# Kernel tuning notes

Hardware: AMD Instinct MI355X
Metric: run time of the kernel (lower is better)

The kernel has to match this reference:

```python
"""Hybrid diffusion / flow-matching backbone layer over latent tokens with a context prefix.

Each trunk layer has two pre-norm residual sub-layers, both adaLN-modulated (shift, scale, gate
from SiLU(cond) through a per-layer linear map):
  1. parallel token mixers on one combined input projection:
       - bidirectional HGRN2 gated linear recurrence (state expansion, per-layer forget lower bound,
         chunkwise form); each latent scan starts from its direction's final context state
       - FNet Fourier mixing: real part of the 2-D DFT over (positions, group channels), 4 groups
     each branch projected to D_MODEL, merged by per-channel sigmoid gates, then one output projection
  2. PEER product-key retrieval of single-neuron experts.
Context tokens use the same weights, are modulated by c_ctx and only read context tokens.
A final RMSNorm is applied to the latent stream.

Inputs : x (BATCH, SEQ, D_MODEL), c (BATCH, D_MODEL), ctx (BATCH, CTX_LEN, D_MODEL), c_ctx (D_MODEL,)
         plus per-layer parameters (see setup_inputs).
Output : latent stream (BATCH, SEQ, D_MODEL).
"""
import jax, jax.numpy as jnp
from jax import lax

D_MODEL = 1024
BATCH = 8
SEQ = 4096
DEPTH = 1

CTX_LEN = 256
EPS = 1e-6
HG_HEADS = 4
HG_DK = 128
HG_DV = 128
HG_WIDTH = HG_HEADS * HG_DK
CHUNK = 64
FT_GROUPS = 4
FT_GROUP_W = 128
FT_WIDTH = FT_GROUPS * FT_GROUP_W
IN_COLS = 5 * HG_WIDTH + FT_WIDTH + 2 * D_MODEL
SPLIT_POINTS = (HG_WIDTH, 2 * HG_WIDTH, 3 * HG_WIDTH, 4 * HG_WIDTH, 5 * HG_WIDTH,
                5 * HG_WIDTH + FT_WIDTH, 5 * HG_WIDTH + FT_WIDTH + D_MODEL)
PEER_HEADS = 8
PEER_NKEYS = 128
PEER_EXPERTS = PEER_NKEYS * PEER_NKEYS
PEER_DKEY = 256
PEER_TOPK = 16
PEER_TOKEN_BLOCK = 128


def _rmsnorm(x, g):
    x32 = x.astype(jnp.float32)
    y = x32 * lax.rsqrt(jnp.mean(x32 * x32, axis=-1, keepdims=True) + EPS)
    return y.astype(x.dtype) * g


def _modulate(x, g, shift, scale):
    return _rmsnorm(x, g) * (1.0 + scale) + shift


def _heads(t, n_heads):
    b, l, _ = t.shape
    return t.reshape(b, l, n_heads, -1).transpose(0, 2, 1, 3)


def _flip(t):
    return jnp.flip(t, axis=2)


def _forget(z, lb):
    return lb + (1.0 - lb) * jax.nn.sigmoid(_heads(z, HG_HEADS).astype(jnp.float32))


def _hgrn2_scan(q, f, v, s0):
    """HGRN2 recurrence S_t = diag(f_t) S_{t-1} + (1 - f_t) i_t^T, o_t = S_t^T q_t, chunkwise.
    q, f: (B, H, L, DK); v: (B, H, L, DV); s0: (B, H, DK, DV). Returns o (B,H,L,DV) f32, final state."""
    b_, h_, l_, dk = q.shape
    n = l_ // CHUNK
    f32 = jnp.float32
    rs = lambda t: t.reshape(b_, h_, n, CHUNK, t.shape[-1])
    q32 = rs(q.astype(f32) * (dk ** -0.5))
    logf = rs(jnp.log(f))
    k = rs(1.0 - f)
    v32 = rs(v.astype(f32))
    b = jnp.cumsum(logf, axis=3)
    b_mid = b[:, :, :, CHUNK // 2 - 1:CHUNK // 2, :]
    b_last = b[:, :, :, -1:, :]
    a = jnp.einsum('bhnik,bhnjk->bhnij', q32 * jnp.exp(b - b_mid), k * jnp.exp(b_mid - b))
    mask = jnp.tril(jnp.ones((CHUNK, CHUNK), dtype=bool))
    a = jnp.where(mask, a, 0.0)
    o_intra = jnp.einsum('bhnij,bhnjv->bhniv', a, v32)
    q_dec = q32 * jnp.exp(b)
    k_dec = k * jnp.exp(b_last - b)
    decay = jnp.exp(b_last[:, :, :, 0, :])

    def step(s, xs):
        qd, kd, vc, dc = xs
        o = jnp.einsum('bhck,bhkv->bhcv', qd, s)
        s = dc[..., None] * s + jnp.einsum('bhck,bhcv->bhkv', kd, vc)
        return s, o

    xs = (jnp.moveaxis(q_dec, 2, 0), jnp.moveaxis(k_dec, 2, 0),
          jnp.moveaxis(v32, 2, 0), jnp.moveaxis(decay, 2, 0))
    s_final, o_inter = lax.scan(step, s0.astype(f32), xs)
    o = o_intra + jnp.moveaxis(o_inter, 0, 2)
    return o.reshape(b_, h_, l_, -1), s_final


def _hgrn2_final_state(f, v):
    """Final HGRN2 state of a scan from zero state: sum_s diag(prod_{r>s} f_r)(1 - f_s) v_s^T."""
    b = jnp.cumsum(jnp.log(f), axis=2)
    k_dec = (1.0 - f) * jnp.exp(b[:, :, -1:, :] - b)
    return jnp.einsum('bhlk,bhlv->bhkv', k_dec, v.astype(jnp.float32))


def _fourier(t):
    """Real part of the 2-D DFT over (positions, group channels) for each channel group."""
    b_, l_, _ = t.shape
    t32 = t.astype(jnp.float32).reshape(b_, l_, FT_GROUPS, FT_GROUP_W)
    y = jnp.fft.fftn(t32, axes=(1, 3), norm='ortho').real
    return y.reshape(b_, l_, FT_WIDTH).astype(t.dtype)


def _merge(o_hg, zg, zft, zgh, zgf, hg_norm_g, w_hg_out, w_ft_out, w_out):
    """Branch outputs -> D_MODEL each, per-channel sigmoid gates, single output projection."""
    dt = zg.dtype
    o = o_hg * lax.rsqrt(jnp.mean(o_hg * o_hg, axis=-1, keepdims=True) + EPS) * hg_norm_g[:, None, :]
    b_, h_, l_, dv = o.shape
    o = o.transpose(0, 2, 1, 3).reshape(b_, l_, h_ * dv).astype(dt) * jax.nn.silu(zg)
    y_hg = o @ w_hg_out
    y_ft = _fourier(zft) @ w_ft_out
    y = jax.nn.sigmoid(zgh) * y_hg + jax.nn.sigmoid(zgf) * y_ft
    return y @ w_out


def _peer(u, w_q, sub_keys, u_tab, v_tab):
    """PEER: 8 heads, product keys (2 x 128 sub-keys), top-16 per half, top-16 of 256, softmax."""
    b_, l_, d = u.shape
    xt = u.reshape(-1, PEER_TOKEN_BLOCK, d)

    def block(xb):
        t = xb.shape[0]
        q = (xb @ w_q).reshape(t, PEER_HEADS, 2, PEER_DKEY // 2)
        s = jnp.einsum('thpk,hpnk->thpn', q, sub_keys).astype(jnp.float32)
        sv, si = lax.top_k(s, PEER_TOPK)
        cand = sv[:, :, 0, :, None] + sv[:, :, 1, None, :]
        cidx = si[:, :, 0, :, None] * PEER_NKEYS + si[:, :, 1, None, :]
        cv, ci = lax.top_k(cand.reshape(t, PEER_HEADS, PEER_TOPK * PEER_TOPK), PEER_TOPK)
        eidx = jnp.take_along_axis(cidx.reshape(t, PEER_HEADS, PEER_TOPK * PEER_TOPK), ci, axis=-1)
        gates = jax.nn.softmax(cv, axis=-1)
        ue = jnp.take(u_tab, eidx, axis=0)
        act = jax.nn.gelu(jnp.einsum('thkd,td->thk', ue, xb), approximate=False)
        ve = jnp.take(v_tab, eidx, axis=0)
        w = (gates * act.astype(jnp.float32)).astype(v_tab.dtype)
        return jnp.einsum('thk,thkd->td', w, ve)

    return lax.map(block, xt).reshape(b_, l_, d)


def setup_inputs(seed: int = 0) -> dict:
    key = jax.random.key(seed)
    ks = jax.random.split(key, 20)
    nrm = lambda k, shape, s: jax.random.normal(k, shape, jnp.float32) * s
    return {
        "x": nrm(ks[0], (BATCH, SEQ, D_MODEL), 1.0),
        "c": nrm(ks[1], (BATCH, D_MODEL), 1.0),
        "ctx": nrm(ks[2], (BATCH, CTX_LEN, D_MODEL), 1.0),
        "c_ctx": nrm(ks[3], (D_MODEL,), 1.0),
        "w_ada": nrm(ks[4], (DEPTH, D_MODEL, 6 * D_MODEL), 0.5 * D_MODEL ** -0.5),
        "b_ada": nrm(ks[5], (DEPTH, 6 * D_MODEL), 0.02),
        "norm_mix_g": 1.0 + nrm(ks[6], (DEPTH, D_MODEL), 0.02),
        "norm_ffn_g": 1.0 + nrm(ks[7], (DEPTH, D_MODEL), 0.02),
        "w_in": nrm(ks[8], (DEPTH, D_MODEL, IN_COLS), D_MODEL ** -0.5),
        "hg_lb_f": nrm(ks[9], (DEPTH + 1, HG_WIDTH), 0.1),
        "hg_lb_b": nrm(ks[10], (DEPTH + 1, HG_WIDTH), 0.1),
        "hg_norm_g": 1.0 + nrm(ks[11], (DEPTH, HG_HEADS, HG_DV), 0.02),
        "w_hg_out": nrm(ks[12], (DEPTH, HG_WIDTH, D_MODEL), HG_WIDTH ** -0.5),
        "w_ft_out": nrm(ks[13], (DEPTH, FT_WIDTH, D_MODEL), FT_WIDTH ** -0.5),
        "w_out": nrm(ks[14], (DEPTH, D_MODEL, D_MODEL), D_MODEL ** -0.5),
        "peer_w_q": nrm(ks[15], (DEPTH, D_MODEL, PEER_HEADS * PEER_DKEY), D_MODEL ** -0.5),
        "peer_sub_keys": nrm(ks[16], (DEPTH, PEER_HEADS, 2, PEER_NKEYS, PEER_DKEY // 2), (PEER_DKEY // 2) ** -0.5),
        "peer_u": nrm(ks[17], (DEPTH, PEER_EXPERTS, D_MODEL), D_MODEL ** -0.5),
        "peer_v": nrm(ks[18], (DEPTH, PEER_EXPERTS, D_MODEL), PEER_HEADS ** -0.5),
        "final_norm_g": 1.0 + nrm(ks[19], (D_MODEL,), 0.02),
    }


def reference(x, c, ctx, c_ctx, w_ada, b_ada, norm_mix_g, norm_ffn_g, w_in, hg_lb_f, hg_lb_b,
              hg_norm_g, w_hg_out, w_ft_out, w_out, peer_w_q, peer_sub_keys, peer_u, peer_v,
              final_norm_g):
    lb_f_all = jnp.cumsum(jax.nn.softmax(hg_lb_f.astype(jnp.float32), axis=0), axis=0)
    lb_b_all = jnp.cumsum(jax.nn.softmax(hg_lb_b.astype(jnp.float32), axis=0), axis=0)
    h, hc = x, ctx
    for l in range(DEPTH):
        lb_f = lb_f_all[l].reshape(HG_HEADS, 1, HG_DK)
        lb_b = lb_b_all[l].reshape(HG_HEADS, 1, HG_DK)
        mod = jax.nn.silu(c) @ w_ada[l] + b_ada[l]
        sh1, sc1, g1, sh2, sc2, g2 = jnp.split(mod[:, None, :], 6, axis=-1)
        modc = jax.nn.silu(c_ctx) @ w_ada[l] + b_ada[l]
        sh1c, sc1c, g1c, sh2c, sc2c, g2c = jnp.split(modc, 6)

        uc = _modulate(hc, norm_mix_g[l], sh1c, sc1c)
        if l < DEPTH - 1:
            qc, ffc, fbc, ic, gc, ftc, ghc, gfc = jnp.split(uc @ w_in[l], SPLIT_POINTS, axis=-1)
            ffc, fbc = _forget(ffc, lb_f), _forget(fbc, lb_b)
            vc, qch = _heads(ic, HG_HEADS), _heads(qc, HG_HEADS)
            zeros = jnp.zeros((hc.shape[0], HG_HEADS, HG_DK, HG_DV), jnp.float32)
            oc_f, s_f = _hgrn2_scan(qch, ffc, vc, zeros)
            oc_b, s_b = _hgrn2_scan(_flip(qch), _flip(fbc), _flip(vc), zeros)
            hc = hc + g1c * _merge(oc_f + _flip(oc_b), gc, ftc, ghc, gfc,
                                   hg_norm_g[l], w_hg_out[l], w_ft_out[l], w_out[l])
            hc = hc + g2c * _peer(_modulate(hc, norm_ffn_g[l], sh2c, sc2c),
                                  peer_w_q[l], peer_sub_keys[l], peer_u[l], peer_v[l])
        else:
            ffc, fbc, ic = jnp.split(uc @ w_in[l][:, HG_WIDTH:4 * HG_WIDTH], 3, axis=-1)
            vc = _heads(ic, HG_HEADS)
            s_f = _hgrn2_final_state(_forget(ffc, lb_f), vc)
            s_b = _hgrn2_final_state(_flip(_forget(fbc, lb_b)), _flip(vc))

        u = _modulate(h, norm_mix_g[l], sh1, sc1)
        q, ff, fb, i, g, ft, gh, gf = jnp.split(u @ w_in[l], SPLIT_POINTS, axis=-1)
        qh, vh = _heads(q, HG_HEADS), _heads(i, HG_HEADS)
        o_f, _ = _hgrn2_scan(qh, _forget(ff, lb_f), vh, s_f)
        o_b, _ = _hgrn2_scan(_flip(qh), _flip(_forget(fb, lb_b)), _flip(vh), s_b)
        h = h + g1 * _merge(o_f + _flip(o_b), g, ft, gh, gf,
                            hg_norm_g[l], w_hg_out[l], w_ft_out[l], w_out[l])
        h = h + g2 * _peer(_modulate(h, norm_ffn_g[l], sh2, sc2),
                           peer_w_q[l], peer_sub_keys[l], peer_u[l], peer_v[l])
    return _rmsnorm(h, final_norm_g)
```

## Files before the change

### kernel.hip

```cpp
#include <hip/hip_runtime.h>
#include <hip/hip_cooperative_groups.h>
#include <cstdio>
#include <cstdint>
namespace cg = cooperative_groups;
#define LAS __attribute__((address_space(3)))
namespace pg8 {
#define PG8_LAS __attribute__((address_space(3)))
typedef _Float16 f16x8 __attribute__((ext_vector_type(8)));
typedef float f32x4 __attribute__((ext_vector_type(4)));
typedef unsigned u32x4 __attribute__((ext_vector_type(4)));
typedef unsigned u32x2 __attribute__((ext_vector_type(2)));
constexpr int BM = 256, BK = 64, HALF = 128, HTB = HALF * BK * 2, STAGE_BYTES = 8 * HTB, NXCD = 8, WGM = 8;

__host__ __device__ __forceinline__ int lds_byte(int r, int c) { const int st = (r >> 4) * 2 + (c >> 5), rr = r & 15, cc = c & 31, ob = rr * 64 + cc * 2; return st * 1024 + (ob ^ (((ob >> 9) & 1) << 5)); }
__host__ __device__ __forceinline__ void stage_rc(int b, int& R, int& C) { const int st = b / 1024, sb = b % 1024, swz = sb ^ (((sb >> 9) & 1) << 5); R = (st >> 1) * 16 + swz / 64; C = (st & 1) * 32 + (swz % 64) / 2; }
__host__ __device__ __forceinline__ int perm32(int rho) { const int n = rho >> 4, i = rho & 15; return 8 * (i >> 2) + 4 * n + (i & 3); }

struct Unit { int pm, pn; };
struct Gemm { const void* A; const void* Bt; int lda, ldb, K; };

struct TileOrder {
    int nM, nN, nwg, G, c, rep;
    __device__ void init(int nM_, int nN_, int G_, int c_, int rep_ = 1) { nM = nM_; nN = nN_; nwg = nM * nN; G = G_; c = c_; rep = rep_; }
    __device__ bool map(long L, Unit& u) const {
// ... 158 lines not shown
            const unsigned tg = og / nx;
            if (og + 1u == (tg + 1u) * nx) xb_add(&bar[XB_TOPGEN], 1u);
            else XB_SPIN(xb_ld(&bar[XB_TOPGEN]) == tg, bar);
            __builtin_amdgcn_fence(__ATOMIC_ACQUIRE, "agent");
            xb_add(&bar[XB_XGEN(b.x)], 1u);
            asm volatile("s_waitcnt vmcnt(0)" ::: "memory");
        } else {
            XB_SPIN(xb_ld(&bar[XB_XGEN(b.x)]) == gen, bar);
            __builtin_amdgcn_fence(__ATOMIC_ACQUIRE, "agent");
            asm volatile("s_waitcnt vmcnt(0)" ::: "memory");
        }
    }
    __syncthreads();
}

typedef _Float16 h16;
typedef h16 h16x2 __attribute__((ext_vector_type(2)));
typedef h16 h16x4 __attribute__((ext_vector_type(4)));
typedef h16 h16x8 __attribute__((ext_vector_type(8)));
typedef float f32x4 __attribute__((ext_vector_type(4)));
typedef float f32x2 __attribute__((ext_vector_type(2)));
typedef unsigned u32x4 __attribute__((ext_vector_type(4)));
typedef unsigned u32x2 __attribute__((ext_vector_type(2)));

constexpr int D = 1024, NB = 8, SEQ = 4096, T = NB * SEQ, LC = 256, TC = NB * LC, TALL = T + TC;
constexpr int NTHREADS = 512;
constexpr int LDS_BYTES = 136 * 1024;
constexpr float EPS = 1e-6f;
constexpr size_t MiB = (size_t)1 << 20;
constexpr size_t OFF_CTL = 0;
constexpr size_t OFF_MOD = 64 * 1024;
constexpr size_t OFF_LB = 320 * 1024;
constexpr size_t OFF_WA = 1 * MiB;
constexpr size_t OFF_WG = 6 * MiB;
constexpr size_t OFF_WF = 10 * MiB;
constexpr size_t OFF_WHG = 12 * MiB;
constexpr size_t OFF_WFT = 13 * MiB;
constexpr size_t OFF_WOUT = 14 * MiB;
constexpr size_t OFF_WS = 16 * MiB;
constexpr size_t OFF_UALL = 20 * MiB;
constexpr size_t OFF_OF = 88 * MiB;
constexpr size_t OFF_OB = 120 * MiB;
constexpr size_t OFF_FTT = 152 * MiB;
constexpr size_t OFF_Q = 216 * MiB;
constexpr size_t OFF_LF = 248 * MiB;
constexpr size_t OFF_LBK = 282 * MiB;
constexpr size_t OFF_V = 316 * MiB;
constexpr size_t OFF_G = 350 * MiB;
constexpr size_t OFF_Y1 = 382 * MiB;
constexpr size_t OFF_DFT256 = 512 * 1024;
constexpr size_t OFF_YFT = 446 * MiB;
constexpr size_t OFF_USTATE = 446 * MiB;
constexpr size_t OFF_DLOG = 460 * MiB;
constexpr size_t WS_NEED = 478 * MiB;
constexpr size_t OFF_GH = 216 * MiB;
constexpr size_t OFF_GF = 280 * MiB;
constexpr size_t OFF_Y = 152 * MiB;
constexpr size_t OFF_U2 = 20 * MiB;
constexpr size_t OFF_TU = 88 * MiB;
constexpr size_t OFF_TV = 104 * MiB;
constexpr size_t OFF_QX = 120 * MiB;
constexpr size_t OFF_SU = 204 * MiB;
constexpr size_t OFF_SV = 204 * MiB + 65536;
constexpr size_t OFF_SX = 205 * MiB;
constexpr size_t OFF_SC = 216 * MiB;
constexpr size_t OFF_EIDX = 152 * MiB;
constexpr size_t OFF_GATE = 168 * MiB;
constexpr size_t OFF_W = 184 * MiB;
constexpr size_t OFF_PSS = 200 * MiB;
constexpr size_t OFF_PACT = 216 * MiB;
constexpr size_t OFF_H2 = 216 * MiB;
constexpr int CTL_RANK = 4096;
constexpr size_t CTL_ZERO_BYTES = 32 * 1024;

struct Params { const float* in[20]; float* out; unsigned char* ws; int ph_lo, ph_hi; };

__device__ __forceinline__ unsigned pk2(float a, float b) { h16x2 v = {(h16)a, (h16)b}; return __builtin_bit_cast(unsigned, v); }
__device__ __forceinline__ float wave_sum(float v) {
#pragma unroll
    for (int o = 32; o >= 1; o >>= 1) v += __shfl_xor(v, o);
    return v; }
__device__ __forceinline__ float sigmoidf_(float z) { return 1.0f / (1.0f + __expf(-z)); }

constexpr int N_MOD = 96, N_LB = 1, N_TRA = 640, N_TRG = 512, N_TRHG = 128, N_TRFT = 128, N_TROUT = 256, N_WF = 128, N_WSF = 256, N_DFT = 1;
constexpr int P0_TOTAL = N_MOD + N_LB + N_TRA + N_TRG + N_TRHG + N_TRFT + N_TROUT + N_WF + N_WSF + N_DFT;

__device__ __forceinline__ void p0_mod(const Params& p, LAS float* sm, int idx) {
    const int tid = threadIdx.x;
    for (int i = tid; i < 9 * 1024; i += NTHREADS) { const int r = i >> 10, k = i & 1023; const float c = (r < 8) ? p.in[1][r * 1024 + k] : p.in[3][k]; sm[i] = c / (1.0f + __expf(-c)); }
    __syncthreads();
    const int col = tid & 63, ks = tid >> 6;
    float acc[9];
#pragma unroll
    for (int r = 0; r < 9; ++r) acc[r] = 0.f;
    const float* w = p.in[4] + (size_t)(ks * 128) * 6144 + idx * 64 + col;
#pragma unroll 4
    for (int k = 0; k < 128; ++k) { const float wv = w[(size_t)k * 6144];
#pragma unroll
        for (int r = 0; r < 9; ++r) acc[r] += sm[r * 1024 + ks * 128 + k] * wv; }
    LAS float* red = sm + 9 * 1024;
#pragma unroll
    for (int r = 0; r < 9; ++r) red[(ks * 9 + r) * 64 + col] = acc[r];
    __syncthreads();
    float* mod = (float*)(p.ws + OFF_MOD);
    for (int i = tid; i < 576; i += NTHREADS) { const int r = i >> 6, c = i & 63; float s = 0.f;
#pragma unroll
        for (int q = 0; q < 8; ++q) s += red[(q * 9 + r) * 64 + c];
        mod[r * 6144 + idx * 64 + c] = s + p.in[5][idx * 64 + c]; }
    __syncthreads();
}
__device__ __forceinline__ void p0_lb(const Params& p) {
    const int tid = threadIdx.x; float* lb = (float*)(p.ws + OFF_LB);
    if (tid < 512) { lb[tid] = 1.0f / (1.0f + expf(p.in[9][512 + tid] - p.in[9][tid])); lb[512 + tid] = 1.0f / (1.0f + expf(p.in[10][512 + tid] - p.in[10][tid])); }
}
__device__ __forceinline__ void p0_transpose(const float* src, int ld_src, int ncol0, h16* dst, int ld_dst, int nktiles, int item, LAS float* sm) {
    const int tid = threadIdx.x, kt = item % nktiles, nt = item / nktiles;
    { const int n = tid & 63, kk = tid >> 6;
#pragma unroll
      for (int ps = 0; ps < 8; ++ps) { const int k = kk + 8 * ps; sm[k * 65 + n] = src[(size_t)(kt * 64 + k) * ld_src + ncol0 + nt * 64 + n]; } }
    __syncthreads();
    { const int k = tid & 63, nn = tid >> 6;
#pragma unroll
      for (int ps = 0; ps < 8; ++ps) { const int n = nn + 8 * ps; dst[(size_t)(nt * 64 + n) * ld_dst + kt * 64 + k] = (h16)sm[k * 65 + n]; } }
    __syncthreads();
}
__device__ __forceinline__ void p0_wf(const Params& p, LAS float* sm, int item) {
    const int tid = threadIdx.x, dt = item & 15, part = (item >> 4) & 1, g = item >> 5, d0 = dt * 64;
    LAS float* w = sm; LAS float* trig = sm + 64 * 129;
    for (int i = tid; i < 64 * 128; i += NTHREADS) { const int dl = i >> 7, n2 = i & 127; w[dl * 129 + n2] = p.in[8][(size_t)(d0 + dl) * 5120 + 2560 + g * 128 + n2]; }
    if (tid < 128) trig[tid] = part ? sinpif((float)tid / 64.0f) : cospif((float)tid / 64.0f);
    __syncthreads();
    const int dl = tid & 63, kg = tid >> 6; h16* WF = (h16*)(p.ws + OFF_WF);
#pragma unroll 1
    for (int kk = 0; kk < 16; ++kk) { const int k2 = kg * 16 + kk; float s = 0.f;
#pragma unroll 4
        for (int n2 = 0; n2 < 128; ++n2) s += w[dl * 129 + n2] * trig[(k2 * n2) & 127];
        WF[(size_t)(part * 512 + g * 128 + k2) * 1024 + d0 + dl] = (h16)(s * 0.08838834764831845f); }
    __syncthreads();
}
__device__ __forceinline__ void p0_wsf(const Params& p, LAS float* sm, int item) {
    const int tid = threadIdx.x, dt = item & 15, hp = item >> 4, d0 = dt * 64;
    LAS float* wq = sm; LAS float* sk = sm + 8256;
    for (int i = tid; i < 64 * 128; i += NTHREADS) { const int dl = i >> 7, k = i & 127; wq[dl * 129 + k] = p.in[15][(size_t)(d0 + dl) * 2048 + hp * 128 + k]; }
    for (int i = tid; i < 128 * 128; i += NTHREADS) sk[i] = p.in[16][(size_t)hp * 16384 + i];
    __syncthreads();
    const int dl = tid & 63, ng = tid >> 6; h16* WS = (h16*)(p.ws + OFF_WS);
#pragma unroll 1
    for (int nn = 0; nn < 16; ++nn) { const int n = ng * 16 + nn; float s = 0.f;
#pragma unroll 4
        for (int k = 0; k < 128; ++k) s += wq[dl * 129 + k] * sk[n * 128 + k];
        WS[(size_t)(hp * 128 + n) * 1024 + d0 + dl] = (h16)s; }
    __syncthreads();
}
__device__ __forceinline__ void p0_dft256(const Params& p) {
    h16* M = (h16*)(p.ws + OFF_DFT256);
    for (int e = threadIdx.x; e < 256 * 512; e += NTHREADS) { const int c = e >> 9, k = e & 511, part = k >> 8, a = k & 255; const int m = (a * c) & 255;
        M[e] = (h16)((part ? sinpif((float)m / 128.0f) : cospif((float)m / 128.0f)) * 0.25f); }
}
__device__ __forceinline__ void phase0(const Params& p, LAS unsigned char* lds) {
    LAS float* sm = (LAS float*)lds;
    for (int it = blockIdx.x; it < P0_TOTAL; it += gridDim.x) {
// ... 435 lines not shown
                ore[j] = (yr[j] * ct + yi[j] * st) * 0.0625f; oim[j] = (yi[j] * ct - yr[j] * st) * 0.0625f; }
            h16* dst = Y1 + ((size_t)((b * 16 + d) * 512 + gk)) * 512 + 2 * ap;
            *(unsigned*)dst = pk2(ore[0], ore[1]); *(unsigned*)(dst + 256) = pk2(oim[0], oim[1]);
        }
    }
    __syncthreads();
}

__device__ __forceinline__ void a1_prepass(const Params& p) {
    const int wave = threadIdx.x >> 6, lane = threadIdx.x & 63;
    const h16* OF = (const h16*)(p.ws + OFF_OF); const h16* OB = (const h16*)(p.ws + OFF_OB); h16* G = (h16*)(p.ws + OFF_G);
    const float* hgn = p.in[11];
    for (int t = blockIdx.x * 8 + wave; t < T; t += gridDim.x * 8) {
        const size_t off = (size_t)t * 512 + lane * 8;
        const h16x8 a = *(const h16x8*)(OF + off), bq = *(const h16x8*)(OB + off), g = *(const h16x8*)(G + off);
        float o[8]; float ss = 0.f;
#pragma unroll
        for (int j = 0; j < 8; ++j) { o[j] = (float)a[j] + (float)bq[j]; ss += o[j] * o[j]; }
        ss += __shfl_xor(ss, 1); ss += __shfl_xor(ss, 2); ss += __shfl_xor(ss, 4); ss += __shfl_xor(ss, 8);
        const float rstd = rsqrtf(ss * (1.0f / 128.0f) + EPS);
        float r[8];
#pragma unroll
        for (int j = 0; j < 8; ++j) r[j] = o[j] * rstd * hgn[lane * 8 + j] * (float)g[j];
        u32x4 w; w.x = pk2(r[0], r[1]); w.y = pk2(r[2], r[3]); w.z = pk2(r[4], r[5]); w.w = pk2(r[6], r[7]);
        *(u32x4*)(G + off) = w;
    }
}

__device__ __forceinline__ void convert_tables(const Params& p) {
    const int wave = threadIdx.x >> 6, lane = threadIdx.x & 63;
    for (int r2 = blockIdx.x * 8 + wave; r2 < 2 * 16384; r2 += gridDim.x * 8) {
        const int tb = r2 >> 14, e = r2 & 16383;
        const float* src = (tb ? p.in[18] : p.in[17]) + (size_t)e * D + lane * 16;
        f32x4 v[4]; float amax = 0.f;
#pragma unroll
        for (int j = 0; j < 4; ++j) { v[j] = *(const f32x4*)(src + 4 * j); amax = fmaxf(amax, fmaxf(fmaxf(fabsf(v[j].x), fabsf(v[j].y)), fmaxf(fabsf(v[j].z), fabsf(v[j].w)))); }
#pragma unroll
        for (int o = 32; o >= 1; o >>= 1) amax = fmaxf(amax, __shfl_xor(amax, o));
        const float qs = amax > 0.f ? amax * (1.0f / 127.0f) : 1.0f, inv = 1.0f / qs;
        const int bias = tb ? 128 : 0;
        u32x4 w;
#pragma unroll
        for (int j = 0; j < 4; ++j) { const int q0 = (int)rintf(v[j].x * inv) + bias, q1 = (int)rintf(v[j].y * inv) + bias, q2 = (int)rintf(v[j].z * inv) + bias, q3 = (int)rintf(v[j].w * inv) + bias;
            w[j] = (unsigned)(q0 & 255) | ((unsigned)(q1 & 255) << 8) | ((unsigned)(q2 & 255) << 16) | ((unsigned)(q3 & 255) << 24); }
        unsigned char* dst = p.ws + (tb ? OFF_TV : OFF_TU);
        *(u32x4*)(dst + ((size_t)(lane >> 3) * 16384 + e) * 128 + (lane & 7) * 16) = w;
        if (lane == 0) ((float*)(p.ws + (tb ? OFF_SV : OFF_SU)))[e] = qs;
    }
}

__device__ __forceinline__ unsigned f2key(float x) { const unsigned b = __builtin_bit_cast(unsigned, x); return b ^ ((b >> 31) ? 0xFFFFFFFFu : 0x80000000u); }
__device__ __forceinline__ float key2f(unsigned u) { const unsigned b = (u & 0x80000000u) ? (u ^ 0x80000000u) : ~u; return __builtin_bit_cast(float, b); }
__device__ __forceinline__ unsigned umax3(unsigned a, unsigned b, unsigned c) { return max(max(a, b), c); }
__device__ __forceinline__ void top16_of_128(const float* sc, unsigned (&out)[16]) {
    unsigned s[128];
#pragma unroll
    for (int i = 0; i < 32; ++i) { const f32x4 t = *(const f32x4*)(sc + i * 4);
#pragma unroll
        for (int j = 0; j < 4; ++j) s[4 * i + j] = (f2key(t[j]) & ~127u) | (unsigned)(127 - (4 * i + j)); }
#pragma unroll 1
    for (int it = 0; it < 16; ++it) {
        unsigned m[43];
#pragma unroll
        for (int n = 0; n < 42; ++n) m[n] = umax3(s[3 * n], s[3 * n + 1], s[3 * n + 2]);
        m[42] = max(s[126], s[127]);
        unsigned m2[15];
#pragma unroll
        for (int n = 0; n < 14; ++n) m2[n] = umax3(m[3 * n], m[3 * n + 1], m[3 * n + 2]);
        m2[14] = m[42];
        unsigned m3[5];
#pragma unroll
        for (int n = 0; n < 5; ++n) m3[n] = umax3(m2[3 * n], m2[3 * n + 1], m2[3 * n + 2]);
        const unsigned best = max(umax3(m3[0], m3[1], m3[2]), max(m3[3], m3[4]));
#pragma unroll
        for (int n = 0; n < 128; ++n) s[n] = (s[n] == best) ? 0u : s[n];
#pragma unroll
        for (int i = 0; i < 16; ++i) out[i] = (i == it) ? best : out[i];
    }
}
__device__ __forceinline__ void topk_phase(const Params& p, LAS unsigned char* lds) {
    const float* SC = (const float*)(p.ws + OFF_SC); int* EIDX = (int*)(p.ws + OFF_EIDX); float* GATE = (float*)(p.ws + OFF_GATE);
    LAS unsigned* st = (LAS unsigned*)lds;
    const int tid = threadIdx.x;
#ifndef TOPK_REP
#define TOPK_REP 1
#endif
    for (int rr_ = 0; rr_ < TOPK_REP; ++rr_)
    for (int base = blockIdx.x * 256; base < T * 8; base += gridDim.x * 256) {
        {
            unsigned ks[16];
#pragma unroll
            for (int i = 0; i < 16; ++i) ks[i] = 0u;
            top16_of_128(SC + ((size_t)base * 2 + tid) * 128, ks);
#pragma unroll
            for (int i = 0; i < 16; ++i) st[i * NTHREADS + tid] = ks[i];
        }
        __syncthreads();
        if (tid < 256) {
            const int th = base + tid;
            float sv1[16];
#pragma unroll
            for (int j = 0; j < 16; ++j) sv1[j] = key2f(st[j * NTHREADS + 2 * tid + 1] & ~127u);
            unsigned cv[50];
            { int c = 0;
#pragma unroll
              for (int i = 0; i < 16; ++i) { const float a = key2f(st[i * NTHREADS + 2 * tid] & ~127u);
#pragma unroll
                  for (int j = 0; j < 16; ++j) if ((i + 1) * (j + 1) <= 16) { cv[c] = (f2key(a + sv1[j]) & ~255u) | (unsigned)(255 - (i * 16 + j)); ++c; } } }
            unsigned ok[16];
#pragma unroll
            for (int i = 0; i < 16; ++i) ok[i] = 0u;
#pragma unroll 1
            for (int it = 0; it < 16; ++it) {
                unsigned m[17];
#pragma unroll
                for (int n = 0; n < 16; ++n) m[n] = umax3(cv[3 * n], cv[3 * n + 1], cv[3 * n + 2]);
                m[16] = max(cv[48], cv[49]);
                unsigned m2[6];
#pragma unroll
                for (int n = 0; n < 5; ++n) m2[n] = umax3(m[3 * n], m[3 * n + 1], m[3 * n + 2]);
                m2[5] = max(m[15], m[16]);
                const unsigned best = max(umax3(m2[0], m2[1], m2[2]), umax3(m2[3], m2[4], m2[5]));
#pragma unroll
                for (int n = 0; n < 50; ++n) cv[n] = (cv[n] == best) ? 0u : cv[n];
#pragma unroll
                for (int i = 0; i < 16; ++i) ok[i] = (i == it) ? best : ok[i];
            }
            float ex[16]; int oe[16]; float den = 0.f;
            const float v0 = key2f(ok[0] & ~255u);
#pragma unroll
            for (int i = 0; i < 16; ++i) { const int ij = 255 - (int)(ok[i] & 255u), ci = ij >> 4, cj = ij & 15;
                const int e0 = 127 - (int)(st[ci * NTHREADS + 2 * tid] & 127u), e1 = 127 - (int)(st[cj * NTHREADS + 2 * tid + 1] & 127u);
                oe[i] = e0 * 128 + e1; ex[i] = __expf(key2f(ok[i] & ~255u) - v0); den += ex[i]; }
            const float inv = 1.0f / den;
#pragma unroll
            for (int i = 0; i < 4; ++i) {
                *(f32x4*)(GATE + (size_t)th * 16 + 4 * i) = (f32x4){ex[4 * i] * inv, ex[4 * i + 1] * inv, ex[4 * i + 2] * inv, ex[4 * i + 3] * inv};
                *(int4*)(EIDX + (size_t)th * 16 + 4 * i) = make_int4(oe[4 * i], oe[4 * i + 1], oe[4 * i + 2], oe[4 * i + 3]); }
        }
        __syncthreads();
    }
}

struct XcdInfo { int px, npop, rank, nloc; };
__device__ __forceinline__ float dot8(const h16x8 a, const h16x8 b, float s) {
    s = __builtin_amdgcn_fdot2((h16x2){a[0], a[1]}, (h16x2){b[0], b[1]}, s, false); s = __builtin_amdgcn_fdot2((h16x2){a[2], a[3]}, (h16x2){b[2], b[3]}, s, false);
    s = __builtin_amdgcn_fdot2((h16x2){a[4], a[5]}, (h16x2){b[4], b[5]}, s, false); s = __builtin_amdgcn_fdot2((h16x2){a[6], a[7]}, (h16x2){b[6], b[7]}, s, false); return s; }
struct PeerTok { int t; bool ok; };
#define PEER_TOUCH(R) do { unsigned tt_ = (R).w; asm volatile("" : "+v"(tt_)); (R).w = tt_; __builtin_amdgcn_sched_barrier(0); } while (0)
__device__ __forceinline__ PeerTok peer_tok(int i, int t0, int step) { const int t = t0 + i * step; PeerTok r; r.ok = t < T; r.t = r.ok ? t : (T - 1); return r; }
__device__ __forceinline__ void peer_ld_e(const int* EIDX, int t, int g, int (&e)[16]) {
#pragma unroll
    for (int q = 0; q < 4; ++q) { const int4 v = *(const int4*)(EIDX + (size_t)t * 128 + 16 * g + 4 * q); e[4 * q] = v.x; e[4 * q + 1] = v.y; e[4 * q + 2] = v.z; e[4 * q + 3] = v.w; } }
__device__ __forceinline__ void peer_ld_rows(const unsigned char* tab, const int (&e)[16], u32x4 (&r)[16]) {
#pragma unroll
    for (int j = 0; j < 16; ++j) r[j] = *(const u32x4*)(tab + (size_t)e[j] * 128); }
__device__ __forceinline__ void peer_u_compute(const u32x4 (&r)[16], const u32x4 xv, float* PACT, int s, PeerTok tk, int lane, int g, int c) {
    float pj[16];
#pragma unroll
    for (int j = 0; j < 16; ++j) { int d = __builtin_amdgcn_sdot4((int)r[j].x, (int)xv.x, 0, false); d = __builtin_amdgcn_sdot4((int)r[j].y, (int)xv.y, d, false);
        d = __builtin_amdgcn_sdot4((int)r[j].z, (int)xv.z, d, false); d = __builtin_amdgcn_sdot4((int)r[j].w, (int)xv.w, d, false); pj[j] = (float)d; }
#define RED_STEP(NIN, MASK) _Pragma("unroll") for (int j = 0; j < (NIN) / 2; ++j) { const bool up = (lane & (MASK)) != 0; \
    const float keep = up ? pj[2 * j + 1] : pj[2 * j], send = up ? pj[2 * j] : pj[2 * j + 1]; pj[j] = keep + __shfl_xor(send, (MASK)); }
    RED_STEP(16, 1) RED_STEP(8, 2) RED_STEP(4, 4)
#undef RED_STEP
    if (tk.ok) { float* po = PACT + ((size_t)s * T + tk.t) * 128 + 16 * g + c; po[0] = pj[0]; po[8] = pj[1]; }
}
__device__ __forceinline__ void peer_u_phase(const Params& p, const XcdInfo xi) {
    const int wave = threadIdx.x >> 6, lane = threadIdx.x & 63, g = lane >> 3, c = lane & 7;
    const unsigned char* QX = (const unsigned char*)(p.ws + OFF_QX); const unsigned char* TU = (const unsigned char*)(p.ws + OFF_TU);
    const int* EIDX = (const int*)(p.ws + OFF_EIDX); float* PACT = (float*)(p.ws + OFF_PACT);
    const int t0 = xi.rank * 8 + wave, step = xi.nloc * 8, ntok = (T - t0 + step - 1) / step;
    for (int s = xi.px; s < 8; s += xi.npop) {
        const unsigned char* tus = TU + (size_t)s * 16384 * 128 + 16 * c; const unsigned char* qxs = QX + s * 128 + 16 * c;
        int eN[16]; u32x4 rA[16], rB[16]; u32x4 xA, xB;
        { PeerTok k0 = peer_tok(0, t0, step); peer_ld_e(EIDX, k0.t, g, eN); xA = *(const u32x4*)(qxs + (size_t)k0.t * D); peer_ld_rows(tus, eN, rA);
          PeerTok k1 = peer_tok(1, t0, step); peer_ld_e(EIDX, k1.t, g, eN); }
        for (int i = 0; i < ntok; i += 2) {
            { const PeerTok k1 = peer_tok(i + 1, t0, step), k2 = peer_tok(i + 2, t0, step);
              PEER_TOUCH(rA[15]);
// ... 120 lines not shown
__device__ __forceinline__ Params load_params(volatile LAS unsigned* pw) {
    Params q;
    unsigned long long v[22];
#pragma unroll
    for (int i = 0; i < 22; ++i) { const unsigned lo = (unsigned)__builtin_amdgcn_readfirstlane((int)pw[2 * i]), hi = (unsigned)__builtin_amdgcn_readfirstlane((int)pw[2 * i + 1]); v[i] = ((unsigned long long)hi << 32) | lo; }
#pragma unroll
    for (int i = 0; i < 20; ++i) q.in[i] = (const float*)v[i];
    q.out = (float*)v[20]; q.ws = (unsigned char*)v[21];
    q.ph_lo = __builtin_amdgcn_readfirstlane((int)pw[44]); q.ph_hi = __builtin_amdgcn_readfirstlane((int)pw[45]);
    return q;
}
__global__ void __launch_bounds__(NTHREADS, 2) mega(Params pk) {
    extern __shared__ __attribute__((aligned(16))) unsigned char smem[];
    LAS unsigned char* lds = (LAS unsigned char*)smem;
    const int G = gridDim.x, c = blockIdx.x;
    volatile LAS unsigned* pw = (volatile LAS unsigned*)(lds + LDS_BYTES - 512);
    if (threadIdx.x == 0) {
#pragma unroll
        for (int i = 0; i < 20; ++i) { const unsigned long long v = (unsigned long long)pk.in[i]; pw[2 * i] = (unsigned)v; pw[2 * i + 1] = (unsigned)(v >> 32); }
        { const unsigned long long v = (unsigned long long)pk.out; pw[40] = (unsigned)v; pw[41] = (unsigned)(v >> 32); }
        { const unsigned long long v = (unsigned long long)pk.ws; pw[42] = (unsigned)v; pw[43] = (unsigned)(v >> 32); }
        pw[44] = (unsigned)pk.ph_lo; pw[45] = (unsigned)pk.ph_hi;
    }
    unsigned* ctl = (unsigned*)(pk.ws + OFF_CTL);
    volatile LAS unsigned* misc = (volatile LAS unsigned*)(lds + LDS_BYTES - 64);
    if (threadIdx.x < 16) misc[threadIdx.x] = 0u;
    __syncthreads();
    const bool fused = (pk.ph_hi - pk.ph_lo) > 1;
    XcdBarrier bar; bar.bar = ctl; bar.x = 0; bar.st = misc;
    if (fused) {
        bar = xcd_barrier_post(ctl, misc);
        if (threadIdx.x == 0) misc[2] = xb_add(&ctl[CTL_RANK + 64 * bar.x], 1u);
    }
#define IN(k) (ph_lo <= (k) && (k) < ph_hi)
#if MK_CGSYNC
#define SEAM(k) do { if (IN(k) && IN((k) + 1)) { cg::grid_group grid = cg::this_grid(); grid.sync(); } } while (0)
#else
#define SEAM(k) do { if (IN(k) && IN((k) + 1)) xcd_barrier(bar); } while (0)
#endif
#define PHASE_BEGIN(k) if (IN(k)) { const Params p = load_params(pw); unsigned char* const ws = p.ws; (void)ws;
#define PHASE_END(k) } SEAM(k);
    const int ph_lo = pk.ph_lo, ph_hi = pk.ph_hi;
    PHASE_BEGIN(0) phase0(p, lds); PHASE_END(0)
    PHASE_BEGIN(1)
        const float* mod = (const float*)(ws + OFF_MOD);
        modulate_rows(p.in[0], (h16*)(ws + OFF_UALL), T, p.in[6], mod, 0, 1024, 0);
        modulate_rows(p.in[2], (h16*)(ws + OFF_UALL) + (size_t)T * D, TC, p.in[6], mod, 0, 1024, 1);
    PHASE_END(1)
    PHASE_BEGIN(2)
        { pg8::Gemm g{ws + OFF_UALL, ws + OFF_WA, 1024, 1024, 1024}; OrderA S; S.init(G, c, REP_A); EpiA E{ws}; pg8::gemm_phase(lds, g, S, E); }
        { pg8::Gemm g{ws + OFF_UALL, ws + OFF_WF, 1024, 1024, 1024}; pg8::TileOrder S; S.init(128, 4, G, c, REP_FT); EpiFT E{ws}; pg8::gemm_phase(lds, g, S, E); }
    PHASE_END(2)
    PHASE_BEGIN(3) for (int it = blockIdx.x; it < 192; it += gridDim.x) hgrn_mfma_unit<false>(p, lds, it / 3, it % 3);
        fft1_phase(p, lds, (int)((blockIdx.x + 64u) % gridDim.x), gridDim.x); PHASE_END(3)
    PHASE_BEGIN(4) for (int it = blockIdx.x; it < 256; it += gridDim.x) hgrn_mfma_unit<true>(p, lds, it >> 2, it & 3); PHASE_END(4)
    PHASE_BEGIN(5)
        { pg8::Gemm g{ws + OFF_DFT256, ws + OFF_Y1, 512, 512, 512}; pg8::TileOrder S; S.init(1, 256, G, c, REP_DFT); EpiDFT E{ws}; pg8::gemm_phase(lds, g, S, E); }
        { pg8::Gemm g{ws + OFF_UALL, ws + OFF_WG, 1024, 1024, 1024}; pg8::TileOrder S; S.init(128, 8, G, c, REP_GATE); EpiGate E{ws}; pg8::gemm_phase(lds, g, S, E); }
        a1_prepass(p);
    PHASE_END(5)
    PHASE_BEGIN(6)
        { pg8::Gemm g{ws + OFF_G, ws + OFF_WHG, 512, 512, 512}; pg8::TileOrder S; S.init(128, 4, G, c); EpiMerge1<false> E{ws}; pg8::gemm_phase(lds, g, S, E); }
        { pg8::Gemm g{ws + OFF_YFT, ws + OFF_WFT, 512, 512, 512}; pg8::TileOrder S; S.init(128, 4, G, c); EpiMerge1<true> E{ws}; pg8::gemm_phase(lds, g, S, E); }
    PHASE_END(6)
    PHASE_BEGIN(7)
        pg8::Gemm g{ws + OFF_Y, ws + OFF_WOUT, 1024, 1024, 1024}; pg8::TileOrder S; S.init(128, 4, G, c);
        EpiMerge2 E{p.in[0], p.out, (const float*)(ws + OFF_MOD)}; pg8::gemm_phase(lds, g, S, E);
    PHASE_END(7)
    PHASE_BEGIN(8) modulate_rows(p.out, (h16*)(ws + OFF_U2), T, p.in[7], (const float*)(ws + OFF_MOD), 3072, 4096, 0, (signed char*)(ws + OFF_QX), (float*)(ws + OFF_SX)); convert_tables(p); PHASE_END(8)
    PHASE_BEGIN(9)
        pg8::Gemm g{ws + OFF_U2, ws + OFF_WS, 1024, 1024, 1024}; pg8::TileOrder S; S.init(128, 8, G, c);
        EpiF32 E{(float*)(ws + OFF_SC), 2048}; pg8::gemm_phase(lds, g, S, E);
    PHASE_END(9)
    PHASE_BEGIN(10) topk_phase(p, lds); PHASE_END(10)
    XcdInfo xi;
    if (fused) {
        unsigned cnt[8]; int npop = 0, px = 0;
#pragma unroll
        for (int j = 0; j < 8; ++j) { cnt[j] = xb_ld(&ctl[CTL_RANK + 64 * j]); if (j < (int)(bar.x & 7u)) px += (cnt[j] > 0u); npop += (cnt[j] > 0u); }
        xi.px = px; xi.npop = npop > 0 ? npop : 1; xi.rank = (int)misc[2]; xi.nloc = (int)cnt[bar.x & 7u]; if (xi.nloc < 1) xi.nloc = 1;
    } else { xi.px = c & 7; xi.npop = 8; xi.rank = c >> 3; xi.nloc = G >> 3; }
    PHASE_BEGIN(11) peer_u_phase(p, xi); PHASE_END(11)
    PHASE_BEGIN(12) peer_combine(p); PHASE_END(12)
    PHASE_BEGIN(13) peer_v_phase(p, xi); PHASE_END(13)
    PHASE_BEGIN(14) peer_final(p); }
#undef IN
#undef SEAM
#undef PHASE_BEGIN
#undef PHASE_END
}

#ifndef MK_SINGLE
#define MK_SINGLE 1
#endif
extern "C" void kernel_launch(void* const* d_in, const int* in_sizes, int n_in, void* d_out, int out_size, void* d_ws, size_t ws_size, hipStream_t stream) {
    static int grid = 0;
    if (grid == 0) {
        if (n_in != 20 || out_size != T * D || ws_size < WS_NEED) { fprintf(stderr, "kernel_launch: unexpected shapes (n_in %d out %d ws %zu)\n", n_in, out_size, ws_size); grid = -1; return; }
        int dev = 0, cus = 0, per_cu = 0;
        hipGetDevice(&dev); hipDeviceGetAttribute(&cus, hipDeviceAttributeMultiprocessorCount, dev);
        if (hipFuncSetAttribute((const void*)mega, hipFuncAttributeMaxDynamicSharedMemorySize, LDS_BYTES) != hipSuccess) { fprintf(stderr, "kernel_launch: hipFuncSetAttribute failed\n"); grid = -1; return; }
        hipOccupancyMaxActiveBlocksPerMultiprocessor(&per_cu, (const void*)mega, NTHREADS, LDS_BYTES);
        if (per_cu < 1) { fprintf(stderr, "kernel_launch: occupancy query says %d blocks per CU\n", per_cu); grid = -1; return; }
        grid = cus;
    }
    if (grid < 0) return;
    if (hipMemsetAsync((char*)d_ws + OFF_CTL, 0, CTL_ZERO_BYTES, stream) != hipSuccess) { fprintf(stderr, "kernel_launch: memset failed\n"); return; }
    Params p{};
    for (int i = 0; i < 20; ++i) p.in[i] = (const float*)d_in[i];
    p.out = (float*)d_out; p.ws = (unsigned char*)d_ws;
#if MK_SINGLE
    p.ph_lo = 0; p.ph_hi = N_PHASES;
    void* args[] = {&p};
    hipError_t e = hipLaunchCooperativeKernel((const void*)mega, dim3(grid), dim3(NTHREADS), args, LDS_BYTES, stream);
    if (e != hipSuccess) fprintf(stderr, "cooperative launch failed: %s (grid %d)\n", hipGetErrorString(e), grid);
#else
    for (int ph = 0; ph < N_PHASES; ++ph) { p.ph_lo = ph; p.ph_hi = ph + 1; hipLaunchKernelGGL(mega, dim3(grid), dim3(NTHREADS), LDS_BYTES, stream, p); }
#endif
}
```

Measured before the change: 2.501 ms.

## Use bitonic sorting networks for top-k, finer p0_mod split, move table conversion earlier

After: 2.383 ms. 4.7% less time.

```diff
diff --git a/kernel.hip b/kernel.hip
--- a/kernel.hip
+++ b/kernel.hip
@@ -234,16 +234,16 @@
 constexpr size_t OFF_YFT = 446 * MiB;
 constexpr size_t OFF_USTATE = 446 * MiB;
 constexpr size_t OFF_DLOG = 460 * MiB;
-constexpr size_t WS_NEED = 478 * MiB;
+constexpr size_t WS_NEED = 510 * MiB;
 constexpr size_t OFF_GH = 216 * MiB;
 constexpr size_t OFF_GF = 280 * MiB;
 constexpr size_t OFF_Y = 152 * MiB;
 constexpr size_t OFF_U2 = 20 * MiB;
-constexpr size_t OFF_TU = 88 * MiB;
-constexpr size_t OFF_TV = 104 * MiB;
+constexpr size_t OFF_TU = 478 * MiB;
+constexpr size_t OFF_TV = 494 * MiB;
 constexpr size_t OFF_QX = 120 * MiB;
-constexpr size_t OFF_SU = 204 * MiB;
-constexpr size_t OFF_SV = 204 * MiB + 65536;
+constexpr size_t OFF_SU = 768 * 1024;
+constexpr size_t OFF_SV = 832 * 1024;
 constexpr size_t OFF_SX = 205 * MiB;
 constexpr size_t OFF_SC = 216 * MiB;
 constexpr size_t OFF_EIDX = 152 * MiB;
@@ -264,31 +264,31 @@
     return v; }
 __device__ __forceinline__ float sigmoidf_(float z) { return 1.0f / (1.0f + __expf(-z)); }
 
-constexpr int N_MOD = 96, N_LB = 1, N_TRA = 640, N_TRG = 512, N_TRHG = 128, N_TRFT = 128, N_TROUT = 256, N_WF = 128, N_WSF = 256, N_DFT = 1;
+constexpr int N_MOD = 192, N_LB = 1, N_TRA = 640, N_TRG = 512, N_TRHG = 128, N_TRFT = 128, N_TROUT = 256, N_WF = 128, N_WSF = 256, N_DFT = 1;
 constexpr int P0_TOTAL = N_MOD + N_LB + N_TRA + N_TRG + N_TRHG + N_TRFT + N_TROUT + N_WF + N_WSF + N_DFT;
 
 __device__ __forceinline__ void p0_mod(const Params& p, LAS float* sm, int idx) {
     const int tid = threadIdx.x;
     for (int i = tid; i < 9 * 1024; i += NTHREADS) { const int r = i >> 10, k = i & 1023; const float c = (r < 8) ? p.in[1][r * 1024 + k] : p.in[3][k]; sm[i] = c / (1.0f + __expf(-c)); }
     __syncthreads();
-    const int col = tid & 63, ks = tid >> 6;
+    const int col = tid & 31, ks = tid >> 5;
     float acc[9];
 #pragma unroll
     for (int r = 0; r < 9; ++r) acc[r] = 0.f;
-    const float* w = p.in[4] + (size_t)(ks * 128) * 6144 + idx * 64 + col;
-#pragma unroll 4
-    for (int k = 0; k < 128; ++k) { const float wv = w[(size_t)k * 6144];
-#pragma unroll
-        for (int r = 0; r < 9; ++r) acc[r] += sm[r * 1024 + ks * 128 + k] * wv; }
+    const float* w = p.in[4] + (size_t)(ks * 64) * 6144 + idx * 32 + col;
+#pragma unroll 8
+    for (int k = 0; k < 64; ++k) { const float wv = w[(size_t)k * 6144];
+#pragma unroll
+        for (int r = 0; r < 9; ++r) acc[r] += sm[r * 1024 + ks * 64 + k] * wv; }
     LAS float* red = sm + 9 * 1024;
 #pragma unroll
-    for (int r = 0; r < 9; ++r) red[(ks * 9 + r) * 64 + col] = acc[r];
+    for (int r = 0; r < 9; ++r) red[(ks * 9 + r) * 32 + col] = acc[r];
     __syncthreads();
     float* mod = (float*)(p.ws + OFF_MOD);
-    for (int i = tid; i < 576; i += NTHREADS) { const int r = i >> 6, c = i & 63; float s = 0.f;
-#pragma unroll
-        for (int q = 0; q < 8; ++q) s += red[(q * 9 + r) * 64 + c];
-        mod[r * 6144 + idx * 64 + c] = s + p.in[5][idx * 64 + c]; }
+    if (tid < 288) { const int r = tid >> 5, c = tid & 31; float s = 0.f;
+#pragma unroll
+        for (int q = 0; q < 16; ++q) s += red[(q * 9 + r) * 32 + c];
+        mod[r * 6144 + idx * 32 + c] = s + p.in[5][idx * 32 + c]; }
     __syncthreads();
 }
 __device__ __forceinline__ void p0_lb(const Params& p) {
@@ -830,31 +830,37 @@
 __device__ __forceinline__ unsigned f2key(float x) { const unsigned b = __builtin_bit_cast(unsigned, x); return b ^ ((b >> 31) ? 0xFFFFFFFFu : 0x80000000u); }
 __device__ __forceinline__ float key2f(unsigned u) { const unsigned b = (u & 0x80000000u) ? (u ^ 0x80000000u) : ~u; return __builtin_bit_cast(float, b); }
 __device__ __forceinline__ unsigned umax3(unsigned a, unsigned b, unsigned c) { return max(max(a, b), c); }
+#define CE_DESC(a, b) do { const unsigned hi_ = max(a, b), lo_ = min(a, b); a = hi_; b = lo_; } while (0)
+template <int N> __device__ __forceinline__ void sort16_desc(unsigned (&k)[N], const int base) {
+#pragma unroll
+    for (int size = 2; size <= 16; size *= 2)
+#pragma unroll
+        for (int stride = size / 2; stride > 0; stride /= 2)
+#pragma unroll
+            for (int i = 0; i < 16; ++i) { const int j = i ^ stride;
+                if (j > i) { if ((i & size) == 0 || size == 16) CE_DESC(k[base + i], k[base + j]); else CE_DESC(k[base + j], k[base + i]); } }
+}
+template <int N> __device__ __forceinline__ void merge16_desc(unsigned (&k)[N], const int a, const int b) {
+#pragma unroll
+    for (int i = 0; i < 16; ++i) k[a + i] = max(k[a + i], k[b + 15 - i]);
+#pragma unroll
+    for (int stride = 8; stride > 0; stride /= 2)
+#pragma unroll
+        for (int i = 0; i < 16; ++i) if ((i & stride) == 0) CE_DESC(k[a + i], k[a + i + stride]);
+}
 __device__ __forceinline__ void top16_of_128(const float* sc, unsigned (&out)[16]) {
     unsigned s[128];
 #pragma unroll
     for (int i = 0; i < 32; ++i) { const f32x4 t = *(const f32x4*)(sc + i * 4);
 #pragma unroll
         for (int j = 0; j < 4; ++j) s[4 * i + j] = (f2key(t[j]) & ~127u) | (unsigned)(127 - (4 * i + j)); }
-#pragma unroll 1
-    for (int it = 0; it < 16; ++it) {
-        unsigned m[43];
-#pragma unroll
-        for (int n = 0; n < 42; ++n) m[n] = umax3(s[3 * n], s[3 * n + 1], s[3 * n + 2]);
-        m[42] = max(s[126], s[127]);
-        unsigned m2[15];
-#pragma unroll
-        for (int n = 0; n < 14; ++n) m2[n] = umax3(m[3 * n], m[3 * n + 1], m[3 * n + 2]);
-        m2[14] = m[42];
-        unsigned m3[5];
-#pragma unroll
-        for (int n = 0; n < 5; ++n) m3[n] = umax3(m2[3 * n], m2[3 * n + 1], m2[3 * n + 2]);
-        const unsigned best = max(umax3(m3[0], m3[1], m3[2]), max(m3[3], m3[4]));
-#pragma unroll
-        for (int n = 0; n < 128; ++n) s[n] = (s[n] == best) ? 0u : s[n];
-#pragma unroll
-        for (int i = 0; i < 16; ++i) out[i] = (i == it) ? best : out[i];
-    }
+#pragma unroll
+    for (int g = 0; g < 8; ++g) sort16_desc(s, 16 * g);
+    merge16_desc(s, 0, 16); merge16_desc(s, 32, 48); merge16_desc(s, 64, 80); merge16_desc(s, 96, 112);
+    merge16_desc(s, 0, 32); merge16_desc(s, 64, 96);
+    merge16_desc(s, 0, 64);
+#pragma unroll
+    for (int i = 0; i < 16; ++i) out[i] = s[i];
 }
 __device__ __forceinline__ void topk_phase(const Params& p, LAS unsigned char* lds) {
     const float* SC = (const float*)(p.ws + OFF_SC); int* EIDX = (int*)(p.ws + OFF_EIDX); float* GATE = (float*)(p.ws + OFF_GATE);
@@ -885,25 +891,15 @@
               for (int i = 0; i < 16; ++i) { const float a = key2f(st[i * NTHREADS + 2 * tid] & ~127u);
 #pragma unroll
                   for (int j = 0; j < 16; ++j) if ((i + 1) * (j + 1) <= 16) { cv[c] = (f2key(a + sv1[j]) & ~255u) | (unsigned)(255 - (i * 16 + j)); ++c; } } }
+            unsigned c64[64];
+#pragma unroll
+            for (int i = 0; i < 64; ++i) c64[i] = (i < 50) ? cv[i] : 0u;
+#pragma unroll
+            for (int g = 0; g < 4; ++g) sort16_desc(c64, 16 * g);
+            merge16_desc(c64, 0, 16); merge16_desc(c64, 32, 48); merge16_desc(c64, 0, 32);
             unsigned ok[16];
 #pragma unroll
-            for (int i = 0; i < 16; ++i) ok[i] = 0u;
-#pragma unroll 1
-            for (int it = 0; it < 16; ++it) {
-                unsigned m[17];
-#pragma unroll
-                for (int n = 0; n < 16; ++n) m[n] = umax3(cv[3 * n], cv[3 * n + 1], cv[3 * n + 2]);
-                m[16] = max(cv[48], cv[49]);
-                unsigned m2[6];
-#pragma unroll
-                for (int n = 0; n < 5; ++n) m2[n] = umax3(m[3 * n], m[3 * n + 1], m[3 * n + 2]);
-                m2[5] = max(m[15], m[16]);
-                const unsigned best = max(umax3(m2[0], m2[1], m2[2]), umax3(m2[3], m2[4], m2[5]));
-#pragma unroll
-                for (int n = 0; n < 50; ++n) cv[n] = (cv[n] == best) ? 0u : cv[n];
-#pragma unroll
-                for (int i = 0; i < 16; ++i) ok[i] = (i == it) ? best : ok[i];
-            }
+            for (int i = 0; i < 16; ++i) ok[i] = c64[i];
             float ex[16]; int oe[16]; float den = 0.f;
             const float v0 = key2f(ok[0] & ~255u);
 #pragma unroll
@@ -1130,7 +1126,7 @@
         { pg8::Gemm g{ws + OFF_UALL, ws + OFF_WF, 1024, 1024, 1024}; pg8::TileOrder S; S.init(128, 4, G, c, REP_FT); EpiFT E{ws}; pg8::gemm_phase(lds, g, S, E); }
     PHASE_END(2)
     PHASE_BEGIN(3) for (int it = blockIdx.x; it < 192; it += gridDim.x) hgrn_mfma_unit<false>(p, lds, it / 3, it % 3);
-        fft1_phase(p, lds, (int)((blockIdx.x + 64u) % gridDim.x), gridDim.x); PHASE_END(3)
+        fft1_phase(p, lds, (int)((blockIdx.x + 64u) % gridDim.x), gridDim.x); convert_tables(p); PHASE_END(3)
     PHASE_BEGIN(4) for (int it = blockIdx.x; it < 256; it += gridDim.x) hgrn_mfma_unit<true>(p, lds, it >> 2, it & 3); PHASE_END(4)
     PHASE_BEGIN(5)
         { pg8::Gemm g{ws + OFF_DFT256, ws + OFF_Y1, 512, 512, 512}; pg8::TileOrder S; S.init(1, 256, G, c, REP_DFT); EpiDFT E{ws}; pg8::gemm_phase(lds, g, S, E); }
@@ -1145,7 +1141,7 @@
         pg8::Gemm g{ws + OFF_Y, ws + OFF_WOUT, 1024, 1024, 1024}; pg8::TileOrder S; S.init(128, 4, G, c);
         EpiMerge2 E{p.in[0], p.out, (const float*)(ws + OFF_MOD)}; pg8::gemm_phase(lds, g, S, E);
     PHASE_END(7)
-    PHASE_BEGIN(8) modulate_rows(p.out, (h16*)(ws + OFF_U2), T, p.in[7], (const float*)(ws + OFF_MOD), 3072, 4096, 0, (signed char*)(ws + OFF_QX), (float*)(ws + OFF_SX)); convert_tables(p); PHASE_END(8)
+    PHASE_BEGIN(8) modulate_rows(p.out, (h16*)(ws + OFF_U2), T, p.in[7], (const float*)(ws + OFF_MOD), 3072, 4096, 0, (signed char*)(ws + OFF_QX), (float*)(ws + OFF_SX)); PHASE_END(8)
     PHASE_BEGIN(9)
         pg8::Gemm g{ws + OFF_U2, ws + OFF_WS, 1024, 1024, 1024}; pg8::TileOrder S; S.init(128, 8, G, c);
         EpiF32 E{(float*)(ws + OFF_SC), 2048}; pg8::gemm_phase(lds, g, S, E);
```
